# Kernel tuning notes

Hardware: AMD Instinct MI355X
Metric: run time of the kernel (lower is better)

## Reference

```python
"""Hybrid diffusion / flow-matching backbone step: parallel head groups per layer
(GQA attention with qk-RMSNorm and 2-D axial rotary | short gated conv | multi-scale
pooling), each branch SiLU-gated (Mamba-block style), one combined input projection,
one output projection, adaLN shift/scale/gate modulation, context as an un-noised prefix.

Inputs:
  x_prompt (BATCH, SEQ, D_MODEL)            context tokens of new requests (group i)
  x_sample (DEC_BATCH, DEC_SEQ, D_MODEL)    noisy latent grid tokens (group ii)
  cache_k  (DEC_BATCH, DEPTH, PAST_LEN, N_KV_HEADS, HEAD_DIM)  cached context keys (qk-normed, no rotary)
  cache_v  (DEC_BATCH, DEPTH, PAST_LEN, N_KV_HEADS, HEAD_DIM)  cached context values
  c        (DEC_BATCH, D_MODEL)             conditioning vector of latent requests
  c_ctx    (D_MODEL,)                       learned constant conditioning of context tokens
  weights (stacked over DEPTH)
Output tuple:
  (y_prompt (BATCH, SEQ, D_MODEL),
   y_sample (DEC_BATCH, DEC_SEQ, D_MODEL),
   new_k    (BATCH, DEPTH, SEQ, N_KV_HEADS, HEAD_DIM),
   new_v    (BATCH, DEPTH, SEQ, N_KV_HEADS, HEAD_DIM))
"""
import jax, jax.numpy as jnp
from jax import lax
import numpy as np

D_MODEL = 1024
BATCH = 16
SEQ = 256
DEPTH = 2
DEC_BATCH = 4
DEC_SEQ = 2048
PAST_LEN = 256

GRID_W = 64
N_HEADS = 8
N_KV_HEADS = 2
HEAD_DIM = D_MODEL // 16
ATTN_W = N_HEADS * HEAD_DIM
KV_W = N_KV_HEADS * HEAD_DIM
CONV_W = D_MODEL // 4
POOL_W = D_MODEL // 4
POOL_WINDOWS = (2, 4, 8, 16)
POOL_GROUP = POOL_W // len(POOL_WINDOWS)
MIX_W = ATTN_W + CONV_W + POOL_W
SPLIT_SIZES = (ATTN_W, KV_W, KV_W, ATTN_W, CONV_W, CONV_W, CONV_W, CONV_W, POOL_W, POOL_W)
IN_W = sum(SPLIT_SIZES)
SPLIT_IDX = [int(i) for i in np.cumsum(SPLIT_SIZES)[:-1]]
CONV_K = 3
ROPE_THETA = 10000.0
Q_BLOCK = 128
EPS = 1e-6


def _rmsnorm(x, g):
    xf = x.astype(jnp.float32)
    y = xf * lax.rsqrt(jnp.mean(xf * xf, axis=-1, keepdims=True) + EPS)
    return (y * g.astype(jnp.float32)).astype(x.dtype)


def _rope_angles(n):
    rows = n // GRID_W
    row = jnp.repeat(jnp.arange(rows), GRID_W).astype(jnp.float32)
    col = jnp.tile(jnp.arange(GRID_W), rows).astype(jnp.float32)
    half = HEAD_DIM // 2
    inv = 1.0 / (ROPE_THETA ** (jnp.arange(0, half, 2, dtype=jnp.float32) / half))
    return row[:, None] * inv, col[:, None] * inv


def _rot(x, ang):
    xf = x.astype(jnp.float32)
    x1, x2 = jnp.split(xf, 2, axis=-1)
    cs = jnp.cos(ang)[None, :, None, :]
    sn = jnp.sin(ang)[None, :, None, :]
    return jnp.concatenate([x1 * cs - x2 * sn, x2 * cs + x1 * sn], axis=-1).astype(x.dtype)


def _apply_rope(x, angs):
    half = HEAD_DIM // 2
    return jnp.concatenate([_rot(x[..., :half], angs[0]), _rot(x[..., half:], angs[1])], axis=-1)


def _attend(q, k, v):
    B, S, H, D = q.shape
    KV = k.shape[2]
    G = H // KV
    nb = S // Q_BLOCK
    qb = q.reshape(B, nb, Q_BLOCK, KV, G, D).transpose(1, 0, 2, 3, 4, 5)
    scale = HEAD_DIM ** -0.5

    def one(qblk):
        s = jnp.einsum('bqkgd,btkd->bkgqt', qblk, k).astype(jnp.float32) * scale
        p = jax.nn.softmax(s, axis=-1)
        return jnp.einsum('bkgqt,btkd->bqkgd', p.astype(v.dtype), v)

    o = lax.map(one, qb)
    return o.transpose(1, 0, 2, 3, 4, 5).reshape(B, S, H * D)


def _short_conv(x, w, b):
    n = x.shape[1]
    xp = jnp.pad(x, ((0, 0), (1, 1), (0, 0)))
    return xp[:, 0:n] * w[0] + xp[:, 1:n + 1] * w[1] + xp[:, 2:n + 2] * w[2] + b


def _pool_mix(u, w_pool, scale):
    n = u.shape[1]
    uf = u.astype(jnp.float32)
    cs = jnp.concatenate([jnp.zeros_like(uf[:, :1]), jnp.cumsum(uf, axis=1)], axis=1)
    t = jnp.arange(n)
    outs = []
    for gi, win in enumerate(POOL_WINDOWS):
        sl = slice(gi * POOL_GROUP, (gi + 1) * POOL_GROUP)
        lo = jnp.clip(t - win // 2, 0, n - 1)
        hi = jnp.clip(t - win // 2 + win - 1, 0, n - 1)
        cnt = (hi - lo + 1).astype(jnp.float32)
        d = (cs[:, hi + 1, sl] - cs[:, lo, sl]) / cnt[None, :, None] - uf[:, :, sl]
        outs.append(jnp.einsum('bnc,cd->bnd', d.astype(u.dtype), w_pool[gi]))
    return jnp.concatenate(outs, axis=-1) * scale


def _layer(x, mod, norm_g, w_in, q_g, k_g, conv_w, conv_b, pool_w, pool_scale, w_out,
           angs, ctx_k, ctx_v):
    B, n, _ = x.shape
    shift, scl, gate = jnp.split(mod, 3, axis=-1)
    xn = _rmsnorm(x, norm_g) * (1 + scl) + shift
    proj = xn @ w_in
    q, k, v, z_a, h_c, b_c, c_c, z_c, u_p, z_p = jnp.split(proj, SPLIT_IDX, axis=-1)
    q = _rmsnorm(q.reshape(B, n, N_HEADS, HEAD_DIM), q_g)
    k = _rmsnorm(k.reshape(B, n, N_KV_HEADS, HEAD_DIM), k_g)
    v = v.reshape(B, n, N_KV_HEADS, HEAD_DIM)
    if angs is None:
        k_all, v_all = k, v
    else:
        q = _apply_rope(q, angs)
        k_all = jnp.concatenate([_apply_rope(k, angs), ctx_k], axis=1)
        v_all = jnp.concatenate([v, ctx_v], axis=1)
    attn = _attend(q, k_all, v_all) * jax.nn.silu(z_a)
    conv = b_c * _short_conv(c_c * h_c, conv_w, conv_b) * jax.nn.silu(z_c)
    pool = _pool_mix(u_p, pool_w, pool_scale) * jax.nn.silu(z_p)
    out = jnp.concatenate([attn, conv, pool], axis=-1) @ w_out
    return x + gate * out, k, v


def setup_inputs(seed: int = 0) -> dict:
    key = jax.random.key(seed)
    ks = jax.random.split(key, 20)
    f32 = jnp.float32
    nrm = lambda k, shape, s: jax.random.normal(k, shape, f32) * s
    return {
        "x_prompt": nrm(ks[0], (BATCH, SEQ, D_MODEL), 1.0),
        "x_sample": nrm(ks[1], (DEC_BATCH, DEC_SEQ, D_MODEL), 1.0),
        "cache_k": nrm(ks[2], (DEC_BATCH, DEPTH, PAST_LEN, N_KV_HEADS, HEAD_DIM), 1.0),
        "cache_v": nrm(ks[3], (DEC_BATCH, DEPTH, PAST_LEN, N_KV_HEADS, HEAD_DIM), 1.0),
        "c": nrm(ks[4], (DEC_BATCH, D_MODEL), 1.0),
        "c_ctx": nrm(ks[5], (D_MODEL,), 1.0),
        "norm_g": 1.0 + nrm(ks[6], (DEPTH, D_MODEL), 0.05),
        "w_ada": nrm(ks[7], (DEPTH, D_MODEL, 3 * D_MODEL), 0.5 * D_MODEL ** -0.5),
        "b_ada": nrm(ks[8], (DEPTH, 3 * D_MODEL), 0.02),
        "w_in": nrm(ks[9], (DEPTH, D_MODEL, IN_W), D_MODEL ** -0.5),
        "q_norm_g": 1.0 + nrm(ks[10], (DEPTH, HEAD_DIM), 0.05),
        "k_norm_g": 1.0 + nrm(ks[11], (DEPTH, HEAD_DIM), 0.05),
        "conv_w": nrm(ks[12], (DEPTH, CONV_K, CONV_W), CONV_K ** -0.5),
        "conv_b": nrm(ks[13], (DEPTH, CONV_W), 0.02),
        "pool_w": nrm(ks[14], (DEPTH, len(POOL_WINDOWS), POOL_GROUP, POOL_GROUP), POOL_GROUP ** -0.5),
        "pool_scale": 1.0 + nrm(ks[15], (DEPTH, POOL_W), 0.1),
        "w_out": nrm(ks[16], (DEPTH, MIX_W, D_MODEL), MIX_W ** -0.5),
        "final_g": 1.0 + nrm(ks[17], (D_MODEL,), 0.05),
    }


def reference(x_prompt, x_sample, cache_k, cache_v, c, c_ctx, norm_g, w_ada, b_ada, w_in,
              q_norm_g, k_norm_g, conv_w, conv_b, pool_w, pool_scale, w_out, final_g):
    h = x_prompt
    new_ks, new_vs = [], []
    for l in range(DEPTH):
        mod = (jax.nn.silu(c_ctx) @ w_ada[l] + b_ada[l])[None, None, :]
        h, k_l, v_l = _layer(h, mod, norm_g[l], w_in[l], q_norm_g[l], k_norm_g[l], conv_w[l],
                             conv_b[l], pool_w[l], pool_scale[l], w_out[l], None, None, None)
        new_ks.append(k_l)
        new_vs.append(v_l)
    y_prompt = _rmsnorm(h, final_g)
    new_k = jnp.stack(new_ks, axis=1)
    new_v = jnp.stack(new_vs, axis=1)

    angs = _rope_angles(x_sample.shape[1])
    z = x_sample
    for l in range(DEPTH):
        mod = (jax.nn.silu(c) @ w_ada[l] + b_ada[l])[:, None, :]
        z, _, _ = _layer(z, mod, norm_g[l], w_in[l], q_norm_g[l], k_norm_g[l], conv_w[l],
                         conv_b[l], pool_w[l], pool_scale[l], w_out[l], angs,
                         cache_k[:, l], cache_v[:, l])
    y_sample = _rmsnorm(z, final_g)
    return (y_prompt, y_sample, new_k, new_v)
```

## Files before the change

### kernel.hip

```cpp
#include <hip/hip_runtime.h>
#include <hip/hip_cooperative_groups.h>
#include <cstdint>
#include <cstdio>
namespace cg = cooperative_groups;

#define LAS __attribute__((address_space(3)))
typedef unsigned short bf16_t;
typedef short bf16x8 __attribute__((ext_vector_type(8)));
typedef short s16x4 __attribute__((ext_vector_type(4)));
typedef float f32x4 __attribute__((ext_vector_type(4)));
typedef float f32x16 __attribute__((ext_vector_type(16)));
typedef unsigned u32x4 __attribute__((ext_vector_type(4)));
typedef unsigned u32x2 __attribute__((ext_vector_type(2)));

constexpr int NTOK = 12288, NCTX = 4096, DM = 1024, INW = 2816;
constexpr size_t OUT_NK = 12582912, OUT_NV = 13631488;
constexpr float EPSF = 1e-6f;
constexpr float QSCALE = 0.125f * 1.4426950408889634f;

struct Params {
    const float *x_prompt, *x_sample, *cache_k, *cache_v, *c, *c_ctx, *norm_g, *w_ada, *b_ada, *w_in, *q_g, *k_g, *conv_w, *conv_b,
        *pool_w, *pool_scale, *w_out, *final_g;
    float* out;
    unsigned* bar;
// ... 328 lines not shown
                }
                if (isq) {
#pragma unroll
                    for (int ni = 0; ni < 4; ++ni) val[ni] = val[ni] * QSCALE;
                }
                bf16_t* pr = p.proj + (size_t)tok * INW + nw + fq * 4;
#pragma unroll
                for (int ni = 0; ni < 4; ++ni) {
                    u32x2 w;
                    w.x = pk_bf16(val[ni][0], val[ni][1]);
                    w.y = pk_bf16(val[ni][2], val[ni][3]);
                    if (STG) *(u32x2*)(ct + (tok - m0t) * 272 + (nw - n0t + fq * 4 + ni * 16) * 2) = w;
                    else *(u32x2*)(pr + ni * 16) = w;
                }
            }
        } else {
            const bool isv = nw < 768;
#pragma unroll
            for (int mi = 0; mi < MI; ++mi) {
                const int tok = mw + mi * 16 + fr;
                bf16_t* pr = p.proj + (size_t)tok * INW + nw + fq * 4;
#pragma unroll
                for (int ni = 0; ni < 4; ++ni) {
                    u32x2 w;
                    w.x = pk_bf16(acc[mi][ni][0], acc[mi][ni][1]);
                    w.y = pk_bf16(acc[mi][ni][2], acc[mi][ni][3]);
                    if (STG) *(u32x2*)(ct + (tok - m0t) * 272 + (nw - n0t + fq * 4 + ni * 16) * 2) = w;
                    else *(u32x2*)(pr + ni * 16) = w;
                }
                if (isv && ctx) {
                    float* nv = p.out + OUT_NV + ((size_t)((tok >> 8) * 2 + layer) * 256 + (tok & 255)) * 128 + (nw - 640) + fq * 4;
#pragma unroll
                    for (int ni = 0; ni < 4; ++ni) *(f32x4*)(nv + ni * 16) = acc[mi][ni];
                }
            }
        }
    } else {
        const int v = mw < NCTX ? 0 : 1 + ((mw - NCTX) >> 11);
        const float* gate = p.modv + (size_t)(layer * 5 + v) * 3072 + 2048 + nw + fq * 4;
        f32x4 gt[4];
#pragma unroll
        for (int ni = 0; ni < 4; ++ni) gt[ni] = *(const f32x4*)(gate + ni * 16);
#pragma unroll
        for (int mi = 0; mi < MI; ++mi) {
            const int tok = mw + mi * 16 + fr;
            const float* ho = (layer == 0 ? (tok < NCTX ? p.x_prompt + (size_t)tok * DM : p.x_sample + (size_t)(tok - NCTX) * DM) : p.h + (size_t)tok * DM) + nw + fq * 4;
            float* hn = (layer == 0 ? p.h : p.out) + (size_t)tok * DM + nw + fq * 4;
#pragma unroll
            for (int ni = 0; ni < 4; ++ni) {
                const f32x4 o = *(const f32x4*)(ho + ni * 16);
                *(f32x4*)(hn + ni * 16) = o + gt[ni] * acc[mi][ni];
            }
        }
    }
}

template <int MODE>
__device__ __forceinline__ void gemm_tile(const Params& p, int layer, int mt, int nt, unsigned char* smem) {
    const int tid = otid(), lane = tid & 63, wave = tid >> 6, wm = wave >> 1, wn = wave & 1;
    const int fr = lane & 15, fq = lane >> 4;
    const int m0 = mt * 128, n0 = nt * 128;
    const bf16_t* A = (MODE == 0 ? p.xn : p.mix) + (size_t)m0 * 1024;
    const bf16_t* B = (MODE == 0 ? p.WinT + (size_t)layer * INW * 1024 : p.WoutT + (size_t)layer * 1024 * 1024) + (size_t)n0 * 1024;
    f32x4 acc[4][4];
#pragma unroll
    for (int i = 0; i < 4; ++i)
#pragma unroll
        for (int j = 0; j < 4; ++j) acc[i][j] = (f32x4){0.f, 0.f, 0.f, 0.f};

    const int srow = tid >> 3, scc = tid & 7;
    const bf16_t* ag = A + (size_t)srow * 1024 + scc * 8;
    const bf16_t* bg = B + (size_t)srow * 1024 + scc * 8;
    const int wofs = srow * 128 + ((scc ^ (srow & 7)) * 16);
    u32x4 raA[4], rbA[4], raB[4], rbB[4];
    auto gload = [&](int kt, u32x4* ra, u32x4* rb) {
#pragma unroll
        for (int i = 0; i < 4; ++i) {
            ra[i] = *(const u32x4*)(ag + (size_t)i * 32 * 1024 + kt * 64);
            rb[i] = *(const u32x4*)(bg + (size_t)i * 32 * 1024 + kt * 64);
        }
    };
    auto swrite = [&](int buf, const u32x4* ra, const u32x4* rb) {
        unsigned char* Aw = smem + buf * 32768;
#pragma unroll
        for (int i = 0; i < 4; ++i) {
            *(u32x4*)(Aw + wofs + i * 4096) = ra[i];
            *(u32x4*)(Aw + 16384 + wofs + i * 4096) = rb[i];
        }
    };
    gload(0, raA, rbA);
    gload(1, raB, rbB);
    swrite(0, raA, rbA);
    __syncthreads();
    const int aro = (wm * 64 + fr) * 128, bro = (wn * 64 + fr) * 128, sw = fr & 7;
    auto step = [&](int kt, u32x4* la, u32x4* lb, const u32x4* wa, const u32x4* wb) {
        const unsigned char* As = smem + (kt & 1) * 32768;
        const unsigned char* Bs = As + 16384;
        bf16x8 af[2][4], bf[2][4];
#pragma unroll
        for (int kk = 0; kk < 2; ++kk) {
            const int co = ((kk * 4 + fq) ^ sw) * 16;
#pragma unroll
            for (int i = 0; i < 4; ++i) {
                af[kk][i] = *(const bf16x8*)(As + aro + i * 2048 + co);
                bf[kk][i] = *(const bf16x8*)(Bs + bro + i * 2048 + co);
            }
        }
        if (kt + 2 < 16) gload(kt + 2, la, lb);
        __builtin_amdgcn_sched_barrier(0);
#pragma unroll
        for (int mi = 0; mi < 4; ++mi)
#pragma unroll
            for (int ni = 0; ni < 4; ++ni) acc[mi][ni] = __builtin_amdgcn_mfma_f32_16x16x32_bf16(bf[0][ni], af[0][mi], acc[mi][ni], 0, 0, 0);
        __builtin_amdgcn_sched_barrier(0);
        if (kt + 1 < 16) swrite((kt + 1) & 1, wa, wb);
        __builtin_amdgcn_sched_barrier(0);
#pragma unroll
        for (int mi = 0; mi < 4; ++mi)
#pragma unroll
            for (int ni = 0; ni < 4; ++ni) acc[mi][ni] = __builtin_amdgcn_mfma_f32_16x16x32_bf16(bf[1][ni], af[1][mi], acc[mi][ni], 0, 0, 0);
        __syncthreads();
    };
    for (int kt = 0; kt < 16; kt += 2) {
        step(kt, raA, rbA, raB, rbB);
        step(kt + 1, raB, rbB, raA, rbA);
    }

    gemm_epilogue<MODE, 4>(p, layer, m0 + wm * 64, n0 + wn * 64, acc, fr, fq);
}

template <int MODE>
__device__ __forceinline__ void gemm_tile256(const Params& p, int layer, int mt, int nt, unsigned char* smem) {
    const int tid = otid(), lane = tid & 63, wave = tid >> 6, wm = wave >> 1, wn = wave & 1;
    const int fr = lane & 15, fq = lane >> 4;
    const int m0 = mt * 256, n0 = nt * 128;
    const bf16_t* A = (MODE == 0 ? p.xn : p.mix) + (size_t)m0 * 1024;
    const bf16_t* B = (MODE == 0 ? p.WinT + (size_t)layer * INW * 1024 : p.WoutT + (size_t)layer * 1024 * 1024) + (size_t)n0 * 1024;
    f32x4 acc[8][4];
#pragma unroll
    for (int i = 0; i < 8; ++i)
#pragma unroll
        for (int j = 0; j < 4; ++j) acc[i][j] = (f32x4){0.f, 0.f, 0.f, 0.f};
    const int srow = tid >> 2, scc = tid & 3;
    const bf16_t* ag = A + (size_t)srow * 1024 + scc * 8;
    const bf16_t* bg = B + (size_t)srow * 1024 + scc * 8;
    const int wofs = srow * 64 + ((scc ^ ((4 - ((srow >> 2) & 3)) & 3)) * 16);
    u32x4 raA[4], rbA[2], raB[4], rbB[2];
    auto gload = [&](int kt, u32x4* ra, u32x4* rb) {
#pragma unroll
        for (int i = 0; i < 4; ++i) ra[i] = *(const u32x4*)(ag + (size_t)i * 64 * 1024 + kt * 32);
#pragma unroll
        for (int i = 0; i < 2; ++i) rb[i] = *(const u32x4*)(bg + (size_t)i * 64 * 1024 + kt * 32);
    };
    auto swrite = [&](int buf, const u32x4* ra, const u32x4* rb) {
        unsigned char* Aw = smem + buf * 24576;
#pragma unroll
        for (int i = 0; i < 4; ++i) *(u32x4*)(Aw + wofs + i * 4096) = ra[i];
#pragma unroll
        for (int i = 0; i < 2; ++i) *(u32x4*)(Aw + 16384 + wofs + i * 4096) = rb[i];
    };
    gload(0, raA, rbA);
    gload(1, raB, rbB);
    swrite(0, raA, rbA);
    __syncthreads();
    const int co = (fq ^ ((4 - ((fr >> 2) & 3)) & 3)) * 16;
    const int aro = (wm * 128 + fr) * 64 + co, bro = (wn * 64 + fr) * 64 + co;
    auto step = [&](int kt, u32x4* la, u32x4* lb, const u32x4* wa, const u32x4* wb) {
        const unsigned char* As = smem + (kt & 1) * 24576;
        const unsigned char* Bs = As + 16384;
        bf16x8 af[8], bf[4];
#pragma unroll
        for (int i = 0; i < 4; ++i) bf[i] = *(const bf16x8*)(Bs + bro + i * 1024);
#pragma unroll
        for (int i = 0; i < 8; ++i) af[i] = *(const bf16x8*)(As + aro + i * 1024);
        if (kt + 2 < 32) gload(kt + 2, la, lb);
        __builtin_amdgcn_sched_barrier(0);
#pragma unroll
        for (int mi = 0; mi < 4; ++mi)
#pragma unroll
            for (int ni = 0; ni < 4; ++ni) acc[mi][ni] = __builtin_amdgcn_mfma_f32_16x16x32_bf16(bf[ni], af[mi], acc[mi][ni], 0, 0, 0);
        __builtin_amdgcn_sched_barrier(0);
        if (kt + 1 < 32) swrite((kt + 1) & 1, wa, wb);
        __builtin_amdgcn_sched_barrier(0);
#pragma unroll
        for (int mi = 4; mi < 8; ++mi)
#pragma unroll
            for (int ni = 0; ni < 4; ++ni) acc[mi][ni] = __builtin_amdgcn_mfma_f32_16x16x32_bf16(bf[ni], af[mi], acc[mi][ni], 0, 0, 0);
        __syncthreads();
    };
    for (int kt = 0; kt < 32; kt += 2) {
        step(kt, raA, rbA, raB, rbB);
        step(kt + 1, raB, rbB, raA, rbA);
    }
    gemm_epilogue<MODE, 8>(p, layer, m0 + wm * 128, n0 + wn * 64, acc, fr, fq);
}

template <int MODE>
__device__ __forceinline__ void gemm_tile256_dma(const Params& p, int layer, int mt, int nt, unsigned char* smem) {
    const int tid = otid(), lane = tid & 63, wave = tid >> 6, wm = wave >> 1, wn = wave & 1;
    const int fr = lane & 15, fq = lane >> 4;
    const int m0 = mt * 256, n0 = nt * 128;
    const bf16_t* A = (MODE == 0 ? p.xn : p.mix) + (size_t)m0 * 1024;
    const bf16_t* B = (MODE == 0 ? p.WinT + (size_t)layer * INW * 1024 : p.WoutT + (size_t)layer * 1024 * 1024) + (size_t)n0 * 1024;
    f32x4 acc[8][4];
#pragma unroll
    for (int i = 0; i < 8; ++i)
#pragma unroll
        for (int j = 0; j < 4; ++j) acc[i][j] = (f32x4){0.f, 0.f, 0.f, 0.f};
    const int lrow = lane >> 2, lc = (lane & 3) ^ ((4 - ((lane >> 4) & 3)) & 3);
    const bf16_t* agp = A + (size_t)(wave * 64 + lrow) * 1024 + lc * 8;
    const bf16_t* bgp = B + (size_t)(wave * 32 + lrow) * 1024 + lc * 8;
    LAS unsigned char* lbase = (LAS unsigned char*)smem;
    const int la_off = wave * 4096 + lane * 16, lb_off = 16384 + wave * 2048 + lane * 16;
    auto dma = [&](int kt, int stage) {
        LAS unsigned char* sb = lbase + stage * 24576;
#pragma unroll
        for (int i = 0; i < 4; ++i)
            __builtin_amdgcn_global_load_lds((const void*)(agp + (size_t)i * 16 * 1024 + kt * 32), (LAS void*)(sb + la_off + i * 1024), 16, 0, 0);
#pragma unroll
        for (int i = 0; i < 2; ++i)
            __builtin_amdgcn_global_load_lds((const void*)(bgp + (size_t)i * 16 * 1024 + kt * 32), (LAS void*)(sb + lb_off + i * 1024), 16, 0, 0);
    };
    dma(0, 0);
    dma(1, 1);
    asm volatile("s_waitcnt vmcnt(6)" ::: "memory");
    __builtin_amdgcn_s_barrier();
    const int co = (fq ^ ((4 - ((fr >> 2) & 3)) & 3)) * 16;
    const int aro = (wm * 128 + fr) * 64 + co, bro = 16384 + (wn * 64 + fr) * 64 + co;
    int st = 0, st2 = 2;
    const unsigned lds0 = (unsigned)(uintptr_t)lbase;
#pragma unroll 1
    for (int kt = 0; kt < 32; ++kt) {
        const unsigned sa = lds0 + st * 24576 + aro, sbb = lds0 + st * 24576 + bro;
        bf16x8 af[8], bf[4];
#define FRAG_RD(dst, addr, OFF) asm volatile("ds_read_b128 %0, %1 offset:" #OFF : "=&v"(dst) : "v"(addr))
        FRAG_RD(bf[0], sbb, 0); FRAG_RD(bf[1], sbb, 1024); FRAG_RD(bf[2], sbb, 2048); FRAG_RD(bf[3], sbb, 3072);
        FRAG_RD(af[0], sa, 0); FRAG_RD(af[1], sa, 1024); FRAG_RD(af[2], sa, 2048); FRAG_RD(af[3], sa, 3072);
        FRAG_RD(af[4], sa, 4096); FRAG_RD(af[5], sa, 5120); FRAG_RD(af[6], sa, 6144); FRAG_RD(af[7], sa, 7168);
#undef FRAG_RD
        __builtin_amdgcn_sched_barrier(0);
        if (kt + 2 < 32) dma(kt + 2, st2);
        __builtin_amdgcn_sched_barrier(0);
        asm volatile("s_waitcnt lgkmcnt(4)" ::: "memory");
        __builtin_amdgcn_sched_barrier(0);
#pragma unroll
        for (int mi = 0; mi < 4; ++mi)
#pragma unroll
            for (int ni = 0; ni < 4; ++ni) acc[mi][ni] = __builtin_amdgcn_mfma_f32_16x16x32_bf16(bf[ni], af[mi], acc[mi][ni], 0, 0, 0);
        __builtin_amdgcn_sched_barrier(0);
        asm volatile("s_waitcnt lgkmcnt(0)" ::: "memory");
        __builtin_amdgcn_sched_barrier(0);
#pragma unroll
        for (int mi = 4; mi < 8; ++mi)
#pragma unroll
            for (int ni = 0; ni < 4; ++ni) acc[mi][ni] = __builtin_amdgcn_mfma_f32_16x16x32_bf16(bf[ni], af[mi], acc[mi][ni], 0, 0, 0);
        __builtin_amdgcn_sched_barrier(0);
        if (kt + 2 < 32) asm volatile("s_waitcnt vmcnt(6)" ::: "memory");
        else asm volatile("s_waitcnt vmcnt(0)" ::: "memory");
        __builtin_amdgcn_s_barrier();
        st = st == 2 ? 0 : st + 1;
        st2 = st2 == 2 ? 0 : st2 + 1;
    }
    if (MODE == 0) {
        gemm_epilogue<0, 8, 1>(p, layer, m0 + wm * 128, n0 + wn * 64, acc, fr, fq, smem, m0, n0);
        __syncthreads();
        u32x4 cv[16];
#pragma unroll
        for (int i = 0; i < 16; ++i) { const int e = tid + 256 * i; cv[i] = *(const u32x4*)(smem + (e >> 4) * 272 + (e & 15) * 16); }
#pragma unroll
        for (int i = 0; i < 16; ++i) { const int e = tid + 256 * i; *(u32x4*)(p.proj + (size_t)(m0 + (e >> 4)) * INW + n0 + (e & 15) * 8) = cv[i]; }
        __syncthreads();
    } else {
#pragma unroll 1
        for (int pass = 0; pass < 2; ++pass) {
            if (wm == pass) {
#pragma unroll
                for (int mi = 0; mi < 8; ++mi)
#pragma unroll
                    for (int ni = 0; ni < 4; ++ni) *(f32x4*)(smem + (mi * 16 + fr) * 528 + (wn * 64 + ni * 16 + fq * 4) * 4) = acc[mi][ni];
            }
            __syncthreads();
            const int rbase = m0 + pass * 128;
            const int c4 = (tid & 31) * 4;
            f32x4 ho[16];
#pragma unroll
            for (int i = 0; i < 16; ++i) {
                const int tok = rbase + (tid >> 5) + 8 * i;
                const float* hp = (layer == 0 ? (tok < NCTX ? p.x_prompt + (size_t)tok * DM : p.x_sample + (size_t)(tok - NCTX) * DM) : p.h + (size_t)tok * DM) + n0 + c4;
                ho[i] = *(const f32x4*)hp;
            }
            const int v = rbase < NCTX ? 0 : 1 + ((rbase - NCTX) >> 11);
            const f32x4 gt = *(const f32x4*)(p.modv + (size_t)(layer * 5 + v) * 3072 + 2048 + n0 + c4);
#pragma unroll
            for (int i = 0; i < 16; ++i) {
                const int row = (tid >> 5) + 8 * i, tok = rbase + row;
                const f32x4 a = *(const f32x4*)(smem + row * 528 + c4 * 4);
                *(f32x4*)((layer == 0 ? p.h : p.out) + (size_t)tok * DM + n0 + c4) = ho[i] + gt * a;
            }
            __syncthreads();
        }
    }
}

template <int MODE>
__device__ __forceinline__ void phase_gemm(const Params& p, int layer, unsigned char* smem) {
    const int NT = MODE == 0 ? 22 : 8;
    const int total = 96 * NT;
    if (gridDim.x == 512) {
        const int xcd = blockIdx.x & 7, slot = blockIdx.x >> 3;
        if (MODE == 0) {
            for (int idx = slot; idx < 128; idx += 64) gemm_tile256_dma<MODE>(p, layer, xcd * 6 + idx % 6, idx / 6, smem);
            if (slot < 8) gemm_tile<MODE>(p, layer, (xcd * 6 + 2 + (slot >> 1)) * 2 + (slot & 1), 21, smem);
        } else {
            if (slot < 32) gemm_tile256_dma<MODE>(p, layer, xcd * 6 + slot % 6, slot / 6, smem);
            else {
                const int d = 32 + ((slot - 32) >> 1);
                gemm_tile<MODE>(p, layer, (xcd * 6 + d % 6) * 2 + (slot & 1), d / 6, smem);
            }
        }
    } else {
        for (int t = blockIdx.x; t < total; t += gridDim.x) gemm_tile<MODE>(p, layer, t / NT, t % NT, smem);
    }
}

template <int VAR>
__device__ __forceinline__ void attn_unit(const Params& p, int layer, int unit, unsigned char* smem) {
    const int tid = otid(), lane = tid & 63, wave = tid >> 6;
    const int r31 = lane & 31, hh = lane >> 5;
    int b, head, qblk, tokbase, nself, ntiles;
    if (unit < 512) { b = unit >> 7; head = (unit >> 4) & 7; qblk = unit & 15; tokbase = NCTX + b * 2048; nself = 2048; ntiles = 36; }
    else { const int u = unit - 512; b = u >> 4; head = (u >> 1) & 7; qblk = u & 1; tokbase = b * 256; nself = 256; ntiles = 4; }
    const int kvh = head >> 2;
    const int qtok = tokbase + qblk * 128 + wave * 32 + r31;
    bf16x8 qf[4];
    {
        const bf16_t* qp = p.proj + (size_t)qtok * INW + head * 64 + hh * 8;
#pragma unroll
        for (int ks = 0; ks < 4; ++ks) qf[ks] = *(const bf16x8*)(qp + ks * 16);
    }
    const bf16_t* kself = p.proj + (size_t)tokbase * INW + 512 + kvh * 64;
    const bf16_t* vself = p.proj + (size_t)tokbase * INW + 640 + kvh * 64;
    const bf16_t* kcache = p.kc + (size_t)((b * 2 + layer) * 2 + kvh) * 256 * 64;
    const bf16_t* vcache = p.vc + (size_t)((b * 2 + layer) * 2 + kvh) * 256 * 64;
    const int srow = tid >> 3, scc = tid & 7;
    const int kwo = srow * 128 + ((scc ^ ((srow >> 1) & 7)) * 16);
    const int vwo = srow * 128 + ((scc ^ (((srow >> 1) & 1) << 2)) * 16);
    u32x4 rkA[2], rvA[2], rkB[2], rvB[2];
    auto gload = [&](int j, u32x4* rk, u32x4* rv) {
        const int key0 = j * 64;
#pragma unroll
        for (int i = 0; i < 2; ++i) {
            const int row = srow + 32 * i;
            if (key0 < nself) {
                rk[i] = *(const u32x4*)(kself + (size_t)(key0 + row) * INW + scc * 8);
                rv[i] = *(const u32x4*)(vself + (size_t)(key0 + row) * INW + scc * 8);
            } else {
                rk[i] = *(const u32x4*)(kcache + (size_t)(key0 - nself + row) * 64 + scc * 8);
                rv[i] = *(const u32x4*)(vcache + (size_t)(key0 - nself + row) * 64 + scc * 8);
            }
        }
    };
    auto swrite = [&](int buf, const u32x4* rk, const u32x4* rv) {
        unsigned char* kb = smem + buf * 16384;
        unsigned char* vb = kb + 8192;
#pragma unroll
        for (int i = 0; i < 2; ++i) {
            *(u32x4*)(kb + kwo + i * 32 * 128) = rk[i];
            *(u32x4*)(vb + vwo + i * 32 * 128) = rv[i];
        }
    };
    f32x16 o[2];
#pragma unroll
    for (int i = 0; i < 16; ++i) { o[0][i] = 0.f; o[1][i] = 0.f; }
    float mrun = 0.f, mmax = -1e30f, lrun = 0.f;
    f32x16 negm, zero16;
#pragma unroll
    for (int i = 0; i < 16; ++i) { negm[i] = 0.f; zero16[i] = 0.f; }
    bool shifted = false;
    gload(0, rkA, rvA);
    swrite(0, rkA, rvA);
    if (ntiles > 1) gload(1, rkB, rvB);
    __syncthreads();
    const int kro = r31 * 128, ksw = (r31 >> 1) & 7;
    const int vq = 4 * hh + ((lane & 15) >> 2);
    const int vsw = ((vq >> 1) & 1) << 2;
    const int vcl = ((lane >> 4) & 1) * 2 + ((lane & 3) >> 1);
    const int vro0 = vq * 128 + (((0 * 4 + vcl) ^ vsw) * 16) + (lane & 1) * 8;
    const int vro1 = vq * 128 + (((1 * 4 + vcl) ^ vsw) * 16) + (lane & 1) * 8;
    auto step = [&](int j, u32x4* lk, u32x4* lv, const u32x4* wk, const u32x4* wv) {
        const unsigned char* kb = smem + (j & 1) * 16384;
        const unsigned char* vb = kb + 8192;
        bf16x8 kf[2][4];
#pragma unroll
        for (int sb = 0; sb < 2; ++sb)
#pragma unroll
            for (int ks = 0; ks < 4; ++ks) kf[sb][ks] = *(const bf16x8*)(kb + sb * 4096 + kro + (((ks * 2 + hh) ^ ksw) * 16));
        if (VAR != 1 && j + 2 < ntiles) gload(j + 2, lk, lv);
        __builtin_amdgcn_sched_barrier(0);
        f32x16 s[2];
#pragma unroll
        for (int ks = 0; ks < 4; ++ks)
#pragma unroll
            for (int sb = 0; sb < 2; ++sb) {
                if (ks == 0) {
                    if (shifted) s[sb] = __builtin_amdgcn_mfma_f32_32x32x16_bf16(kf[sb][ks], qf[ks], negm, 0, 0, 0);
                    else s[sb] = __builtin_amdgcn_mfma_f32_32x32x16_bf16(kf[sb][ks], qf[ks], zero16, 0, 0, 0);
                } else s[sb] = __builtin_amdgcn_mfma_f32_32x32x16_bf16(kf[sb][ks], qf[ks], s[sb], 0, 0, 0);
            }
        __builtin_amdgcn_sched_barrier(0);
        bf16x8 vf[2][2][2];
#pragma unroll
        for (int sb = 0; sb < 2; ++sb)
#pragma unroll
            for (int s2 = 0; s2 < 2; ++s2)
#pragma unroll
                for (int dt = 0; dt < 2; ++dt) {
                    const LAS unsigned char* va = (const LAS unsigned char*)(vb) + (sb * 32 + s2 * 16) * 128 + (dt ? vro1 : vro0);
                    const s16x4 a0 = __builtin_amdgcn_ds_read_tr16_b64_v4i16((LAS s16x4*)(va));
                    const s16x4 a1 = __builtin_amdgcn_ds_read_tr16_b64_v4i16((LAS s16x4*)(va + 8 * 128));
                    vf[sb][s2][dt] = (bf16x8){a0[0], a0[1], a0[2], a0[3], a1[0], a1[1], a1[2], a1[3]};
                }
        __builtin_amdgcn_sched_barrier(0);
        float mloc = max3_f(s[0][0], s[1][0], s[0][1]);
        mloc = max3_f(mloc, s[1][1], s[0][2]);
#pragma unroll
        for (int i = 2; i < 16; ++i) mloc = max3_f(mloc, s[1][i], s[0][(i + 1) & 15]);
        float lsum = 0.f;
#pragma unroll
        for (int sb = 0; sb < 2; ++sb)
#pragma unroll
            for (int i = 0; i < 16; ++i) { if (VAR != 2) { s[sb][i] = __builtin_amdgcn_exp2f(s[sb][i]); lsum += s[sb][i]; } }
        lrun += lsum;
        bf16x8 pf[2][2];
#pragma unroll
        for (int sb = 0; sb < 2; ++sb)
#pragma unroll
            for (int s2 = 0; s2 < 2; ++s2) {
                u32x4 pw;
                pw.x = pk_bf16(s[sb][s2 * 8 + 0], s[sb][s2 * 8 + 1]);
                pw.y = pk_bf16(s[sb][s2 * 8 + 2], s[sb][s2 * 8 + 3]);
                pw.z = pk_bf16(s[sb][s2 * 8 + 4], s[sb][s2 * 8 + 5]);
                pw.w = pk_bf16(s[sb][s2 * 8 + 6], s[sb][s2 * 8 + 7]);
                pf[sb][s2] = __builtin_bit_cast(bf16x8, pw);
            }
        __builtin_amdgcn_sched_barrier(0);
#pragma unroll
        for (int sb = 0; sb < 2; ++sb)
#pragma unroll
            for (int s2 = 0; s2 < 2; ++s2)
#pragma unroll
                for (int dt = 0; dt < 2; ++dt) o[dt] = __builtin_amdgcn_mfma_f32_32x32x16_bf16(vf[sb][s2][dt], pf[sb][s2], o[dt], 0, 0, 0);
        __builtin_amdgcn_sched_barrier(0);
        mloc = fmaxf(mloc, __shfl_xor(mloc, 32));
        mmax = fmaxf(mmax, mrun + mloc);
        if (__builtin_expect(__any(fabsf(mmax - mrun) > 40.0f), 0)) {
            asm volatile("" ::: "memory");
            const float alpha = __builtin_amdgcn_exp2f(mrun - mmax);
            mrun = mmax;
            lrun *= alpha;
            shifted = true;
#pragma unroll
            for (int i = 0; i < 16; ++i) { o[0][i] *= alpha; o[1][i] *= alpha; negm[i] = -mrun; }
        }
        if (VAR != 1 && j + 1 < ntiles) swrite((j + 1) & 1, wk, wv);
        __syncthreads();
    };
    for (int j = 0; j < ntiles; j += 2) {
        step(j, rkA, rvA, rkB, rvB);
        step(j + 1, rkB, rvB, rkA, rvA);
    }
    const float ltot = lrun + __shfl_xor(lrun, 32);
    const float inv = 1.0f / ltot;
    const bf16_t* zp = p.proj + (size_t)qtok * INW + 768 + head * 64;
    bf16_t* mp = (VAR == 0 ? p.mix : p.xn) + (size_t)qtok * DM + head * 64;
#pragma unroll
    for (int dt = 0; dt < 2; ++dt)
#pragma unroll
        for (int rq = 0; rq < 4; ++rq) {
            const int d0 = dt * 32 + 8 * rq + 4 * hh;
            const u32x2 zz = *(const u32x2*)(zp + d0);
            const float z0 = bf_lo(zz.x), z1 = bf_hi(zz.x), z2 = bf_lo(zz.y), z3 = bf_hi(zz.y);
            u32x2 w;
            w.x = pk_bf16(o[dt][rq * 4 + 0] * inv * silu_f(z0), o[dt][rq * 4 + 1] * inv * silu_f(z1));
            w.y = pk_bf16(o[dt][rq * 4 + 2] * inv * silu_f(z2), o[dt][rq * 4 + 3] * inv * silu_f(z3));
            *(u32x2*)(mp + d0) = w;
        }
}

__device__ __forceinline__ void unpack8(const u32x4 u, float* f) {
    f[0] = bf_lo(u.x); f[1] = bf_hi(u.x); f[2] = bf_lo(u.y); f[3] = bf_hi(u.y);
    f[4] = bf_lo(u.z); f[5] = bf_hi(u.z); f[6] = bf_lo(u.w); f[7] = bf_hi(u.w);
}

__device__ __forceinline__ void pool_item(const Params& p, int layer, int pi, unsigned char* smem) {
    const int tid = otid(), lane = tid & 63, gi = tid >> 6;
    const int fr = lane & 15, fq = lane >> 4;
    const int T0 = pi * 64;
    int seqstart, seqlen;
    if (T0 < NCTX) { seqstart = T0 & ~255; seqlen = 256; } else { seqstart = NCTX + ((T0 - NCTX) & ~2047); seqlen = 2048; }
    const int toff = T0 - seqstart;
    for (int e = tid; e < 79 * 32; e += 256) {
        const int r = e >> 5, c = e & 31;
        const int s = toff - 8 + r;
        if (s >= 0 && s < seqlen) *(u32x4*)(smem + r * 528 + c * 16) = *(const u32x4*)(p.proj + (size_t)(seqstart + s) * INW + 2304 + c * 8);
    }
    __syncthreads();
    const int win = 2 << gi, half = win >> 1;
    bf16x8 wf[4][2];
    {
        const bf16_t* wp = p.PoolT + (size_t)((layer * 4 + gi) * 64) * 64;
#pragma unroll
        for (int ni = 0; ni < 4; ++ni)
#pragma unroll
            for (int kk = 0; kk < 2; ++kk) wf[ni][kk] = *(const bf16x8*)(wp + (ni * 16 + fr) * 64 + kk * 32 + fq * 8);
    }
#pragma unroll 1
    for (int mi = 0; mi < 4; ++mi) {
        f32x4 acc[4];
#pragma unroll
        for (int j = 0; j < 4; ++j) acc[j] = (f32x4){0.f, 0.f, 0.f, 0.f};
        const int tt = mi * 16 + fr;
        const int ts = toff + tt;
        int lo = ts - half, hi = ts - half + win - 1;
        lo = lo < 0 ? 0 : lo;
        hi = hi > seqlen - 1 ? seqlen - 1 : hi;
        const float rc = 1.0f / (float)(hi - lo + 1);
        const int r0 = lo - toff + 8, r1 = hi - toff + 8, rs = tt + 8;
#pragma unroll
        for (int kk = 0; kk < 2; ++kk) {
            const int co = (gi * 64 + kk * 32 + fq * 8) * 2;
            float sum[8];
#pragma unroll
            for (int e = 0; e < 8; ++e) sum[e] = 0.f;
            for (int r = r0; r <= r1; ++r) {
                float f[8];
                unpack8(*(const u32x4*)(smem + r * 528 + co), f);
#pragma unroll
                for (int e = 0; e < 8; ++e) sum[e] += f[e];
            }
            float us[8];
            unpack8(*(const u32x4*)(smem + rs * 528 + co), us);
            u32x4 dw;
            dw.x = pk_bf16(sum[0] * rc - us[0], sum[1] * rc - us[1]);
            dw.y = pk_bf16(sum[2] * rc - us[2], sum[3] * rc - us[3]);
            dw.z = pk_bf16(sum[4] * rc - us[4], sum[5] * rc - us[5]);
            dw.w = pk_bf16(sum[6] * rc - us[6], sum[7] * rc - us[7]);
            const bf16x8 df = __builtin_bit_cast(bf16x8, dw);
#pragma unroll
            for (int ni = 0; ni < 4; ++ni) acc[ni] = __builtin_amdgcn_mfma_f32_16x16x32_bf16(wf[ni][kk], df, acc[ni], 0, 0, 0);
        }
        const int tok = T0 + tt;
#pragma unroll
        for (int ni = 0; ni < 4; ++ni) {
            const int ch = gi * 64 + ni * 16 + fq * 4;
            const f32x4 ps = *(const f32x4*)(p.pool_scale + layer * 256 + ch);
            const u32x2 zz = *(const u32x2*)(p.proj + (size_t)tok * INW + 2560 + ch);
            u32x2 w;
            w.x = pk_bf16(acc[ni][0] * ps[0] * silu_f(bf_lo(zz.x)), acc[ni][1] * ps[1] * silu_f(bf_hi(zz.x)));
            w.y = pk_bf16(acc[ni][2] * ps[2] * silu_f(bf_lo(zz.y)), acc[ni][3] * ps[3] * silu_f(bf_hi(zz.y)));
            *(u32x2*)(p.mix + (size_t)tok * DM + 768 + ch) = w;
        }
    }
    __syncthreads();
}

__device__ __forceinline__ void conv_item(const Params& p, int layer, int ci) {
    const int tid = otid();
    const int ch = (tid & 31) * 8, tg = tid >> 5;
    const int T0 = ci * 64 + tg * 8;
    int seqstart, seqlen;
    if (T0 < NCTX) { seqstart = T0 & ~255; seqlen = 256; } else { seqstart = NCTX + ((T0 - NCTX) & ~2047); seqlen = 2048; }
    const int seqend = seqstart + seqlen;
    float w0[8], w1[8], w2[8], bb[8];
    {
        const float* cw = p.conv_w + (size_t)layer * 768 + ch;
#pragma unroll
        for (int e = 0; e < 8; ++e) { w0[e] = cw[e]; w1[e] = cw[256 + e]; w2[e] = cw[512 + e]; bb[e] = p.conv_b[layer * 256 + ch + e]; }
    }
    auto ldx = [&](int tok, float* x) {
        if (tok >= seqstart && tok < seqend) {
            float hc[8], cc[8];
            unpack8(*(const u32x4*)(p.proj + (size_t)tok * INW + 1280 + ch), hc);
            unpack8(*(const u32x4*)(p.proj + (size_t)tok * INW + 1792 + ch), cc);
#pragma unroll
            for (int e = 0; e < 8; ++e) x[e] = hc[e] * cc[e];
        } else {
#pragma unroll
            for (int e = 0; e < 8; ++e) x[e] = 0.f;
        }
    };
    float xm[8], x0[8], xp[8];
    ldx(T0 - 1, xm);
    ldx(T0, x0);
    for (int t = 0; t < 8; ++t) {
        const int tok = T0 + t;
        ldx(tok + 1, xp);
        float bc[8], zc[8], o[8];
        unpack8(*(const u32x4*)(p.proj + (size_t)tok * INW + 1536 + ch), bc);
        unpack8(*(const u32x4*)(p.proj + (size_t)tok * INW + 2048 + ch), zc);
#pragma unroll
        for (int e = 0; e < 8; ++e) {
            const float y = xm[e] * w0[e] + x0[e] * w1[e] + xp[e] * w2[e] + bb[e];
            o[e] = bc[e] * y * silu_f(zc[e]);
        }
        u32x4 w;
        w.x = pk_bf16(o[0], o[1]); w.y = pk_bf16(o[2], o[3]); w.z = pk_bf16(o[4], o[5]); w.w = pk_bf16(o[6], o[7]);
        *(u32x4*)(p.mix + (size_t)tok * DM + 512 + ch) = w;
#pragma unroll
        for (int e = 0; e < 8; ++e) { xm[e] = x0[e]; x0[e] = xp[e]; }
    }
}

__device__ __forceinline__ void phase_mixer(const Params& p, int layer, unsigned char* smem) {
    for (int it = blockIdx.x; it < 768 + 192 + 192; it += gridDim.x) {
        if (it < 768) {
            attn_unit<0>(p, layer, it, smem);
        }
        else if (it < 960) pool_item(p, layer, it - 768, smem);
        else conv_item(p, layer, it - 960);
    }
}

__global__ void __launch_bounds__(256, 2) mega(Params p, int lo, int hi) {
    __shared__ __attribute__((aligned(16))) unsigned char smem[73728];
    __shared__ uint4 xbw;
    if (p.use_cg) cg::this_grid().sync();
    if (threadIdx.x == 0) xbw = make_uint4(0u, 0u, 0u, 0u);
    __syncthreads();
    XcdBarrier xb = xcd_barrier_post(p.bar, (volatile LAS unsigned*)&xbw);
    for (int ph = lo; ph < hi; ++ph) {
        if (ph > lo) xcd_barrier(xb);
        if (ph == 0) phase_prep(p, smem);
        else if (ph == 9) phase_final(p);
        else {
            const int layer = (ph - 1) >> 2, ty = (ph - 1) & 3;
            if (ty == 0) phase_xn(p, layer);
            else if (ty == 1) phase_gemm<0>(p, layer, smem);
            else if (ty == 2) phase_mixer(p, layer, smem);
            else phase_gemm<1>(p, layer, smem);
        }
    }
}

#ifndef MK_MULTI
#define MK_MULTI 0
#endif

extern "C" void kernel_launch(void* const* d_in, const int* in_sizes, int n_in, void* d_out, int out_size, void* d_ws, size_t ws_size,
                              hipStream_t stream) {
    static int grid_blocks = 0;
    if (!grid_blocks) {
        int dev = 0, cus = 0, per_cu = 0;
        hipGetDevice(&dev);
        hipDeviceGetAttribute(&cus, hipDeviceAttributeMultiprocessorCount, dev);
        hipOccupancyMaxActiveBlocksPerMultiprocessor(&per_cu, mega, 256, 0);
        if (per_cu > 2) per_cu = 2;
        if (per_cu < 1) per_cu = 1;
        grid_blocks = cus * per_cu;
    }
    Params p{};
    const float* const* in = (const float* const*)d_in;
    p.x_prompt = in[0]; p.x_sample = in[1]; p.cache_k = in[2]; p.cache_v = in[3]; p.c = in[4]; p.c_ctx = in[5]; p.norm_g = in[6];
    p.w_ada = in[7]; p.b_ada = in[8]; p.w_in = in[9]; p.q_g = in[10]; p.k_g = in[11]; p.conv_w = in[12]; p.conv_b = in[13];
    p.pool_w = in[14]; p.pool_scale = in[15]; p.w_out = in[16]; p.final_g = in[17];
    p.out = (float*)d_out;
    unsigned char* ws = (unsigned char*)d_ws;
    size_t off = 0;
    auto take = [&](size_t bytes) { unsigned char* r = ws + off; off += (bytes + 255) & ~(size_t)255; return r; };
    p.bar = (unsigned*)take(XCD_BAR_WORDS * 4);
    p.modv = (float*)take(2 * 5 * 3072 * 4);
    p.rope = (float*)take(2048 * 4);
    p.WinT = (bf16_t*)take((size_t)2 * INW * 1024 * 2);
    p.WoutT = (bf16_t*)take((size_t)2 * 1024 * 1024 * 2);
    p.PoolT = (bf16_t*)take(2 * 4 * 64 * 64 * 2);
    p.kc = (bf16_t*)take(262144 * 2);
    p.vc = (bf16_t*)take(262144 * 2);
    p.h = (float*)take((size_t)NTOK * DM * 4);
    p.xn = (bf16_t*)take((size_t)NTOK * DM * 2);
    p.proj = (bf16_t*)take((size_t)NTOK * INW * 2);
    p.mix = (bf16_t*)take((size_t)NTOK * DM * 2);
    p.use_cg = 0;
    p.pad = 0;
    hipMemsetAsync(p.bar, 0, XCD_BAR_WORDS * 4, stream);
#if MK_MULTI
    for (int ph = 0; ph < 10; ++ph) {
        int lo = ph, hi = ph + 1;
        void* args[] = {&p, &lo, &hi};
        hipError_t e = hipLaunchCooperativeKernel((void*)mega, dim3(grid_blocks), dim3(256), args, 0, stream);
        if (e != hipSuccess) fprintf(stderr, "launch failed: %s\n", hipGetErrorString(e));
    }
#else
    int lo = 0, hi = 10;
    void* args[] = {&p, &lo, &hi};
    hipError_t e = hipLaunchCooperativeKernel((void*)mega, dim3(grid_blocks), dim3(256), args, 0, stream);
    if (e != hipSuccess) fprintf(stderr, "cooperative launch failed: %s (grid %d)\n", hipGetErrorString(e), grid_blocks);
#endif
}
```

Measured before the change: 595.1 us.

## Rebalance mixer work across blocks and split GEMM tail into DMA pieces

The tail column tile of the input-projection GEMM is now split into 64-row pieces spread over 16 slots per XCD, using a triple-buffered global-to-LDS DMA pipeline in place of the generic tile path. The mixer phase assigns work statically for a 512-block grid. Each block runs one sequence-attention unit, then the lower half runs a second attention unit while the upper half handles pool and conv items, which are halved to 32 tokens each to improve balance. Pool and conv are rewritten with compile-time window sizes, fully unrolled masked sums, and all global loads issued up front, which cuts serial latency but raises register pressure.

```diff
diff --git a/kernel.hip b/kernel.hip
--- a/kernel.hip
+++ b/kernel.hip
@@ -654,6 +654,70 @@
     }
 }
 
+__device__ __forceinline__ void gemm_piece64_dma(const Params& p, int layer, int m0, int n0, unsigned char* smem) {
+    const int tid = otid(), lane = tid & 63, wave = tid >> 6, wm = wave >> 1, wn = wave & 1;
+    const int fr = lane & 15, fq = lane >> 4;
+    const bf16_t* A = p.xn + (size_t)m0 * 1024;
+    const bf16_t* B = p.WinT + (size_t)layer * INW * 1024 + (size_t)n0 * 1024;
+    f32x4 acc[2][4];
+#pragma unroll
+    for (int i = 0; i < 2; ++i)
+#pragma unroll
+        for (int j = 0; j < 4; ++j) acc[i][j] = (f32x4){0.f, 0.f, 0.f, 0.f};
+    const int lrow = lane >> 2, lc = (lane & 3) ^ ((4 - ((lane >> 4) & 3)) & 3);
+    const bf16_t* agp = A + (size_t)(wave * 16 + lrow) * 1024 + lc * 8;
+    const bf16_t* bgp = B + (size_t)(wave * 32 + lrow) * 1024 + lc * 8;
+    LAS unsigned char* lbase = (LAS unsigned char*)smem;
+    const int la_off = wave * 1024 + lane * 16, lb_off = 4096 + wave * 2048 + lane * 16;
+    auto dma = [&](int kt, int stage) {
+        LAS unsigned char* sb = lbase + stage * 12288;
+        __builtin_amdgcn_global_load_lds((const void*)(agp + kt * 32), (LAS void*)(sb + la_off), 16, 0, 0);
+#pragma unroll
+        for (int i = 0; i < 2; ++i)
+            __builtin_amdgcn_global_load_lds((const void*)(bgp + (size_t)i * 16 * 1024 + kt * 32), (LAS void*)(sb + lb_off + i * 1024), 16, 0, 0);
+    };
+    dma(0, 0);
+    dma(1, 1);
+    asm volatile("s_waitcnt vmcnt(3)" ::: "memory");
+    __builtin_amdgcn_s_barrier();
+    const int co = (fq ^ ((4 - ((fr >> 2) & 3)) & 3)) * 16;
+    const int aro = (wm * 32 + fr) * 64 + co, bro = 4096 + (wn * 64 + fr) * 64 + co;
+    int st = 0, st2 = 2;
+    const unsigned lds0 = (unsigned)(uintptr_t)lbase;
+#pragma unroll 1
+    for (int kt = 0; kt < 32; ++kt) {
+        const unsigned sa = lds0 + st * 12288 + aro, sbb = lds0 + st * 12288 + bro;
+        bf16x8 af[2], bf[4];
+#define FRAG_RD(dst, addr, OFF) asm volatile("ds_read_b128 %0, %1 offset:" #OFF : "=&v"(dst) : "v"(addr))
+        FRAG_RD(bf[0], sbb, 0); FRAG_RD(bf[1], sbb, 1024); FRAG_RD(bf[2], sbb, 2048); FRAG_RD(bf[3], sbb, 3072);
+        FRAG_RD(af[0], sa, 0); FRAG_RD(af[1], sa, 1024);
+#undef FRAG_RD
+        __builtin_amdgcn_sched_barrier(0);
+        if (kt + 2 < 32) dma(kt + 2, st2);
+        __builtin_amdgcn_sched_barrier(0);
+        asm volatile("s_waitcnt lgkmcnt(0)" ::: "memory");
+        __builtin_amdgcn_sched_barrier(0);
+#pragma unroll
+        for (int mi = 0; mi < 2; ++mi)
+#pragma unroll
+            for (int ni = 0; ni < 4; ++ni) acc[mi][ni] = __builtin_amdgcn_mfma_f32_16x16x32_bf16(bf[ni], af[mi], acc[mi][ni], 0, 0, 0);
+        __builtin_amdgcn_sched_barrier(0);
+        if (kt + 2 < 32) asm volatile("s_waitcnt vmcnt(3)" ::: "memory");
+        else asm volatile("s_waitcnt vmcnt(0)" ::: "memory");
+        __builtin_amdgcn_s_barrier();
+        st = st == 2 ? 0 : st + 1;
+        st2 = st2 == 2 ? 0 : st2 + 1;
+    }
+    gemm_epilogue<0, 2, 1>(p, layer, m0 + wm * 32, n0 + wn * 64, acc, fr, fq, smem, m0, n0);
+    __syncthreads();
+    u32x4 cv[4];
+#pragma unroll
+    for (int i = 0; i < 4; ++i) { const int e = tid + 256 * i; cv[i] = *(const u32x4*)(smem + (e >> 4) * 272 + (e & 15) * 16); }
+#pragma unroll
+    for (int i = 0; i < 4; ++i) { const int e = tid + 256 * i; *(u32x4*)(p.proj + (size_t)(m0 + (e >> 4)) * INW + n0 + (e & 15) * 8) = cv[i]; }
+    __syncthreads();
+}
+
 template <int MODE>
 __device__ __forceinline__ void phase_gemm(const Params& p, int layer, unsigned char* smem) {
     const int NT = MODE == 0 ? 22 : 8;
@@ -662,7 +726,7 @@
         const int xcd = blockIdx.x & 7, slot = blockIdx.x >> 3;
         if (MODE == 0) {
             for (int idx = slot; idx < 128; idx += 64) gemm_tile256_dma<MODE>(p, layer, xcd * 6 + idx % 6, idx / 6, smem);
-            if (slot < 8) gemm_tile<MODE>(p, layer, (xcd * 6 + 2 + (slot >> 1)) * 2 + (slot & 1), 21, smem);
+            if (slot < 16) gemm_piece64_dma(p, layer, (xcd * 6 + 2 + (slot >> 2)) * 256 + (slot & 3) * 64, 21 * 128, smem);
         } else {
             if (slot < 32) gemm_tile256_dma<MODE>(p, layer, xcd * 6 + slot % 6, slot / 6, smem);
             else {
@@ -844,54 +908,46 @@
     f[4] = bf_lo(u.z); f[5] = bf_hi(u.z); f[6] = bf_lo(u.w); f[7] = bf_hi(u.w);
 }
 
-__device__ __forceinline__ void pool_item(const Params& p, int layer, int pi, unsigned char* smem) {
-    const int tid = otid(), lane = tid & 63, gi = tid >> 6;
-    const int fr = lane & 15, fq = lane >> 4;
-    const int T0 = pi * 64;
-    int seqstart, seqlen;
-    if (T0 < NCTX) { seqstart = T0 & ~255; seqlen = 256; } else { seqstart = NCTX + ((T0 - NCTX) & ~2047); seqlen = 2048; }
-    const int toff = T0 - seqstart;
-    for (int e = tid; e < 79 * 32; e += 256) {
-        const int r = e >> 5, c = e & 31;
-        const int s = toff - 8 + r;
-        if (s >= 0 && s < seqlen) *(u32x4*)(smem + r * 528 + c * 16) = *(const u32x4*)(p.proj + (size_t)(seqstart + s) * INW + 2304 + c * 8);
-    }
-    __syncthreads();
-    const int win = 2 << gi, half = win >> 1;
-    bf16x8 wf[4][2];
-    {
-        const bf16_t* wp = p.PoolT + (size_t)((layer * 4 + gi) * 64) * 64;
-#pragma unroll
-        for (int ni = 0; ni < 4; ++ni)
-#pragma unroll
-            for (int kk = 0; kk < 2; ++kk) wf[ni][kk] = *(const bf16x8*)(wp + (ni * 16 + fr) * 64 + kk * 32 + fq * 8);
-    }
-#pragma unroll 1
-    for (int mi = 0; mi < 4; ++mi) {
-        f32x4 acc[4];
-#pragma unroll
-        for (int j = 0; j < 4; ++j) acc[j] = (f32x4){0.f, 0.f, 0.f, 0.f};
-        const int tt = mi * 16 + fr;
-        const int ts = toff + tt;
-        int lo = ts - half, hi = ts - half + win - 1;
+template <int WIN>
+__device__ __forceinline__ void pool_group(const Params& p, int layer, int T0, int toff, int seqlen, int gi, int fr, int fq, const bf16x8 (&wf)[4][2],
+                                           const f32x4 (&ps)[4], const unsigned char* smem) {
+    constexpr int HALF = WIN / 2;
+    u32x2 zz[2][4];
+#pragma unroll
+    for (int mi = 0; mi < 2; ++mi)
+#pragma unroll
+        for (int ni = 0; ni < 4; ++ni) zz[mi][ni] = *(const u32x2*)(p.proj + (size_t)(T0 + mi * 16 + fr) * INW + 2560 + gi * 64 + ni * 16 + fq * 4);
+#pragma unroll
+    for (int mi = 0; mi < 2; ++mi) {
+        const int tt = mi * 16 + fr, ts = toff + tt, tok = T0 + tt;
+        int lo = ts - HALF, hi = ts - HALF + WIN - 1;
         lo = lo < 0 ? 0 : lo;
         hi = hi > seqlen - 1 ? seqlen - 1 : hi;
         const float rc = 1.0f / (float)(hi - lo + 1);
-        const int r0 = lo - toff + 8, r1 = hi - toff + 8, rs = tt + 8;
+        f32x4 acc[4];
+#pragma unroll
+        for (int j = 0; j < 4; ++j) acc[j] = (f32x4){0.f, 0.f, 0.f, 0.f};
 #pragma unroll
         for (int kk = 0; kk < 2; ++kk) {
             const int co = (gi * 64 + kk * 32 + fq * 8) * 2;
+            u32x4 rw[WIN];
+#pragma unroll
+            for (int j = 0; j < WIN; ++j) rw[j] = *(const u32x4*)(smem + (tt + 8 - HALF + j) * 528 + co);
+            const u32x4 self = *(const u32x4*)(smem + (tt + 8) * 528 + co);
             float sum[8];
 #pragma unroll
             for (int e = 0; e < 8; ++e) sum[e] = 0.f;
-            for (int r = r0; r <= r1; ++r) {
+#pragma unroll
+            for (int j = 0; j < WIN; ++j) {
+                const int sq = ts - HALF + j;
+                const float m = (sq >= 0 && sq < seqlen) ? 1.0f : 0.0f;
                 float f[8];
-                unpack8(*(const u32x4*)(smem + r * 528 + co), f);
-#pragma unroll
-                for (int e = 0; e < 8; ++e) sum[e] += f[e];
+                unpack8(rw[j], f);
+#pragma unroll
+                for (int e = 0; e < 8; ++e) sum[e] = fmaf(f[e], m, sum[e]);
             }
             float us[8];
-            unpack8(*(const u32x4*)(smem + rs * 528 + co), us);
+            unpack8(self, us);
             u32x4 dw;
             dw.x = pk_bf16(sum[0] * rc - us[0], sum[1] * rc - us[1]);
             dw.y = pk_bf16(sum[2] * rc - us[2], sum[3] * rc - us[3]);
@@ -901,75 +957,131 @@
 #pragma unroll
             for (int ni = 0; ni < 4; ++ni) acc[ni] = __builtin_amdgcn_mfma_f32_16x16x32_bf16(wf[ni][kk], df, acc[ni], 0, 0, 0);
         }
-        const int tok = T0 + tt;
 #pragma unroll
         for (int ni = 0; ni < 4; ++ni) {
             const int ch = gi * 64 + ni * 16 + fq * 4;
-            const f32x4 ps = *(const f32x4*)(p.pool_scale + layer * 256 + ch);
-            const u32x2 zz = *(const u32x2*)(p.proj + (size_t)tok * INW + 2560 + ch);
             u32x2 w;
-            w.x = pk_bf16(acc[ni][0] * ps[0] * silu_f(bf_lo(zz.x)), acc[ni][1] * ps[1] * silu_f(bf_hi(zz.x)));
-            w.y = pk_bf16(acc[ni][2] * ps[2] * silu_f(bf_lo(zz.y)), acc[ni][3] * ps[3] * silu_f(bf_hi(zz.y)));
+            w.x = pk_bf16(acc[ni][0] * ps[ni][0] * silu_f(bf_lo(zz[mi][ni].x)), acc[ni][1] * ps[ni][1] * silu_f(bf_hi(zz[mi][ni].x)));
+            w.y = pk_bf16(acc[ni][2] * ps[ni][2] * silu_f(bf_lo(zz[mi][ni].y)), acc[ni][3] * ps[ni][3] * silu_f(bf_hi(zz[mi][ni].y)));
             *(u32x2*)(p.mix + (size_t)tok * DM + 768 + ch) = w;
         }
     }
+}
+
+__device__ __forceinline__ void pool_item(const Params& p, int layer, int pi, unsigned char* smem) {
+    const int tid = otid(), lane = tid & 63, gi = tid >> 6;
+    const int fr = lane & 15, fq = lane >> 4;
+    const int T0 = pi * 32;
+    int seqstart, seqlen;
+    if (T0 < NCTX) { seqstart = T0 & ~255; seqlen = 256; } else { seqstart = NCTX + ((T0 - NCTX) & ~2047); seqlen = 2048; }
+    const int toff = T0 - seqstart;
+    u32x4 st[6];
+#pragma unroll
+    for (int i = 0; i < 6; ++i) {
+        const int e = tid + 256 * i, r = e >> 5, c = e & 31;
+        int sq = toff - 8 + r;
+        sq = sq < 0 ? 0 : (sq > seqlen - 1 ? seqlen - 1 : sq);
+        if (e < 47 * 32) st[i] = *(const u32x4*)(p.proj + (size_t)(seqstart + sq) * INW + 2304 + c * 8);
+    }
+    bf16x8 wf[4][2];
+    f32x4 ps[4];
+    {
+        const bf16_t* wp = p.PoolT + (size_t)((layer * 4 + gi) * 64) * 64;
+#pragma unroll
+        for (int ni = 0; ni < 4; ++ni) {
+#pragma unroll
+            for (int kk = 0; kk < 2; ++kk) wf[ni][kk] = *(const bf16x8*)(wp + (ni * 16 + fr) * 64 + kk * 32 + fq * 8);
+            ps[ni] = *(const f32x4*)(p.pool_scale + layer * 256 + gi * 64 + ni * 16 + fq * 4);
+        }
+    }
+#pragma unroll
+    for (int i = 0; i < 6; ++i) {
+        const int e = tid + 256 * i, r = e >> 5, c = e & 31;
+        if (e < 47 * 32) *(u32x4*)(smem + r * 528 + c * 16) = st[i];
+    }
+    __syncthreads();
+    if (gi == 0) pool_group<2>(p, layer, T0, toff, seqlen, gi, fr, fq, wf, ps, smem);
+    else if (gi == 1) pool_group<4>(p, layer, T0, toff, seqlen, gi, fr, fq, wf, ps, smem);
+    else if (gi == 2) pool_group<8>(p, layer, T0, toff, seqlen, gi, fr, fq, wf, ps, smem);
+    else pool_group<16>(p, layer, T0, toff, seqlen, gi, fr, fq, wf, ps, smem);
     __syncthreads();
 }
 
 __device__ __forceinline__ void conv_item(const Params& p, int layer, int ci) {
     const int tid = otid();
     const int ch = (tid & 31) * 8, tg = tid >> 5;
-    const int T0 = ci * 64 + tg * 8;
+    const int T0 = ci * 32 + tg * 4;
     int seqstart, seqlen;
     if (T0 < NCTX) { seqstart = T0 & ~255; seqlen = 256; } else { seqstart = NCTX + ((T0 - NCTX) & ~2047); seqlen = 2048; }
     const int seqend = seqstart + seqlen;
-    float w0[8], w1[8], w2[8], bb[8];
+    u32x4 rh[6], rc[6], rb[4], rz[4];
+#pragma unroll
+    for (int i = 0; i < 6; ++i) {
+        int tok = T0 - 1 + i;
+        tok = tok < seqstart ? seqstart : (tok > seqend - 1 ? seqend - 1 : tok);
+        rh[i] = *(const u32x4*)(p.proj + (size_t)tok * INW + 1280 + ch);
+        rc[i] = *(const u32x4*)(p.proj + (size_t)tok * INW + 1792 + ch);
+    }
+#pragma unroll
+    for (int i = 0; i < 4; ++i) {
+        rb[i] = *(const u32x4*)(p.proj + (size_t)(T0 + i) * INW + 1536 + ch);
+        rz[i] = *(const u32x4*)(p.proj + (size_t)(T0 + i) * INW + 2048 + ch);
+    }
+    f32x4 wv[8];
     {
         const float* cw = p.conv_w + (size_t)layer * 768 + ch;
 #pragma unroll
-        for (int e = 0; e < 8; ++e) { w0[e] = cw[e]; w1[e] = cw[256 + e]; w2[e] = cw[512 + e]; bb[e] = p.conv_b[layer * 256 + ch + e]; }
-    }
-    auto ldx = [&](int tok, float* x) {
-        if (tok >= seqstart && tok < seqend) {
-            float hc[8], cc[8];
-            unpack8(*(const u32x4*)(p.proj + (size_t)tok * INW + 1280 + ch), hc);
-            unpack8(*(const u32x4*)(p.proj + (size_t)tok * INW + 1792 + ch), cc);
-#pragma unroll
-            for (int e = 0; e < 8; ++e) x[e] = hc[e] * cc[e];
-        } else {
-#pragma unroll
-            for (int e = 0; e < 8; ++e) x[e] = 0.f;
-        }
-    };
-    float xm[8], x0[8], xp[8];
-    ldx(T0 - 1, xm);
-    ldx(T0, x0);
-    for (int t = 0; t < 8; ++t) {
-        const int tok = T0 + t;
-        ldx(tok + 1, xp);
+        for (int r = 0; r < 3; ++r) { wv[r * 2] = *(const f32x4*)(cw + r * 256); wv[r * 2 + 1] = *(const f32x4*)(cw + r * 256 + 4); }
+        wv[6] = *(const f32x4*)(p.conv_b + layer * 256 + ch);
+        wv[7] = *(const f32x4*)(p.conv_b + layer * 256 + ch + 4);
+    }
+    float x[6][8];
+#pragma unroll
+    for (int i = 0; i < 6; ++i) {
+        const int tok = T0 - 1 + i;
+        const float valid = (tok >= seqstart && tok < seqend) ? 1.0f : 0.0f;
+        float hc[8], cc[8];
+        unpack8(rh[i], hc);
+        unpack8(rc[i], cc);
+#pragma unroll
+        for (int e = 0; e < 8; ++e) x[i][e] = hc[e] * cc[e] * valid;
+    }
+#pragma unroll
+    for (int t = 0; t < 4; ++t) {
         float bc[8], zc[8], o[8];
-        unpack8(*(const u32x4*)(p.proj + (size_t)tok * INW + 1536 + ch), bc);
-        unpack8(*(const u32x4*)(p.proj + (size_t)tok * INW + 2048 + ch), zc);
+        unpack8(rb[t], bc);
+        unpack8(rz[t], zc);
 #pragma unroll
         for (int e = 0; e < 8; ++e) {
-            const float y = xm[e] * w0[e] + x0[e] * w1[e] + xp[e] * w2[e] + bb[e];
+            const float y = x[t][e] * wv[e >> 2][e & 3] + x[t + 1][e] * wv[2 + (e >> 2)][e & 3] + x[t + 2][e] * wv[4 + (e >> 2)][e & 3] + wv[6 + (e >> 2)][e & 3];
             o[e] = bc[e] * y * silu_f(zc[e]);
         }
         u32x4 w;
         w.x = pk_bf16(o[0], o[1]); w.y = pk_bf16(o[2], o[3]); w.z = pk_bf16(o[4], o[5]); w.w = pk_bf16(o[6], o[7]);
-        *(u32x4*)(p.mix + (size_t)tok * DM + 512 + ch) = w;
-#pragma unroll
-        for (int e = 0; e < 8; ++e) { xm[e] = x0[e]; x0[e] = xp[e]; }
+        *(u32x4*)(p.mix + (size_t)(T0 + t) * DM + 512 + ch) = w;
     }
 }
 
 __device__ __forceinline__ void phase_mixer(const Params& p, int layer, unsigned char* smem) {
-    for (int it = blockIdx.x; it < 768 + 192 + 192; it += gridDim.x) {
-        if (it < 768) {
-            attn_unit<0>(p, layer, it, smem);
-        }
-        else if (it < 960) pool_item(p, layer, it - 768, smem);
-        else conv_item(p, layer, it - 960);
+    if (gridDim.x == 512) {
+        const int b = blockIdx.x;
+        attn_unit<0>(p, layer, b, smem);
+        if (b < 256) {
+            attn_unit<0>(p, layer, 512 + b, smem);
+        } else {
+#pragma unroll 1
+            for (int k = 0; k < 3; ++k) {
+                const int idx = (b - 256) + 256 * k;
+                if (idx < 384) pool_item(p, layer, idx, smem);
+                else conv_item(p, layer, idx - 384);
+            }
+        }
+    } else {
+        for (int it = blockIdx.x; it < 768 + 384 + 384; it += gridDim.x) {
+            if (it < 768) attn_unit<0>(p, layer, it, smem);
+            else if (it < 1152) pool_item(p, layer, it - 768, smem);
+            else conv_item(p, layer, it - 1152);
+        }
     }
 }
 
```

New measurement: 580.6 us. 2.4% less time.
